# Kernel optimization log

Hardware: AMD Instinct MI355X
Metric: run time of the kernel (lower is better)

The kernel has to match this reference:

```python
import jax, jax.numpy as jnp
from jax import lax


D_MODEL = 1024
BATCH = 16
SEQ = 4096
DEPTH = 2
DEC_BATCH = 2
DEC_SEQ = 16384

GRID_W = 64
HEAD_DIM = 64
NA_HEADS = 8
RW_HEADS = 8
NA_WIDTH = NA_HEADS * HEAD_DIM
RW_WIDTH = RW_HEADS * HEAD_DIM
MIX_WIDTH = NA_WIDTH + RW_WIDTH
WIN_ROWS_MAX = 8
WIN_COLS = 16
DECAY_LORA = 64
AAA_LORA = 64
GATE_LORA = 128
N_DIR = 2
RW_COLS = 3 * RW_WIDTH + N_DIR * DECAY_LORA + N_DIR * AAA_LORA + GATE_LORA
PROJ_WIDTH = 3 * NA_WIDTH + RW_COLS
D_FF = 2816
PLE_DIM = 256
NORM_EPS = 1e-6
LNX_EPS = 64e-5
DECAY_SCALE = 0.606531


def rms_norm(x, g):
    xf = x.astype(jnp.float32)
    y = xf * lax.rsqrt(jnp.mean(xf * xf, axis=-1, keepdims=True) + NORM_EPS)
    return (y * g.astype(jnp.float32)).astype(x.dtype)


def swiglu(x, wg, wu, wd):
    return (jax.nn.silu(x @ wg) * (x @ wu)) @ wd


def centred_shift_delta(u):
    prev = jnp.pad(u[:, :-1], ((0, 0), (1, 0), (0, 0)))
    nxt = jnp.pad(u[:, 1:], ((0, 0), (0, 1), (0, 0)))
    return 0.5 * (prev + nxt) - u


def neighbourhood_attention(q, k, v, rpb):
    B, T, _ = q.shape
    rows = T // GRID_W
    wr = min(WIN_ROWS_MAX, rows)
    scale = HEAD_DIM ** -0.5

    def grid(z):
        return z.reshape(B, rows, GRID_W, NA_HEADS, HEAD_DIM)

    qg = grid(q * scale)
    kg = grid(k)
    vg = grid(v)
    col = jnp.arange(GRID_W)
    col_start = jnp.clip(col - WIN_COLS // 2, 0, GRID_W - WIN_COLS)
    col_idx = col_start[:, None] + jnp.arange(WIN_COLS)[None, :]
    col_bias_idx = col_idx - col[:, None] + (WIN_COLS - 1)

    def one_row(args):
        i, q_row = args
        row_start = jnp.clip(i - wr // 2, 0, rows - wr)
        k_rows = lax.dynamic_slice_in_dim(kg, row_start, wr, axis=1)
        v_rows = lax.dynamic_slice_in_dim(vg, row_start, wr, axis=1)
        k_win = k_rows[:, :, col_idx]
        v_win = v_rows[:, :, col_idx]
        row_bias_idx = row_start + jnp.arange(wr) - i + (WIN_ROWS_MAX - 1)
        bias = rpb[:, row_bias_idx[:, None, None], col_bias_idx[None, :, :]]
        s = jnp.einsum('bjhd,bajchd->bhjac', q_row, k_win).astype(jnp.float32)
        s = s + jnp.transpose(bias, (0, 2, 1, 3)).astype(jnp.float32)[None]
        p = jax.nn.softmax(s.reshape(B, NA_HEADS, GRID_W, wr * WIN_COLS), axis=-1)
        p = p.reshape(B, NA_HEADS, GRID_W, wr, WIN_COLS).astype(v.dtype)
        return jnp.einsum('bhjac,bajchd->bjhd', p, v_win)

    o = lax.map(one_row, (jnp.arange(rows), jnp.moveaxis(qg, 1, 0)))
    return jnp.moveaxis(o, 0, 1).reshape(B, T, NA_WIDTH)


def wkv7_scan(r, w, k, v, a, b, reverse):
    T, B, H, N = r.shape

    def step(S, inp):
        r_t, w_t, k_t, v_t, a_t, b_t = inp
        sa = jnp.einsum('bhvk,bhk->bhv', S, a_t)
        S = S * w_t[:, :, None, :] + sa[..., None] * b_t[:, :, None, :] + v_t[..., None] * k_t[:, :, None, :]
        y = jnp.einsum('bhvk,bhk->bhv', S, r_t)
        return S, y

    S0 = jnp.zeros((B, H, N, N), jnp.float32)
    _, y = lax.scan(step, S0, (r, w, k, v, a, b), reverse=reverse)
    return y


def rwkv7_bidirectional(u, mu, w0, w_up, a0, a_up, g_up, k_k, k_a, r_k, lnx_w, lnx_b):
    B, T, _ = u.shape
    out_dtype = u.dtype
    u = (u + mu * centred_shift_delta(u)).astype(jnp.float32)
    r = u[..., 0:RW_WIDTH]
    k = u[..., RW_WIDTH:2 * RW_WIDTH]
    v = u[..., 2 * RW_WIDTH:3 * RW_WIDTH]
    lo = 3 * RW_WIDTH
    w_low = [u[..., lo + d * DECAY_LORA:lo + (d + 1) * DECAY_LORA] for d in range(N_DIR)]
    lo = lo + N_DIR * DECAY_LORA
    a_low = [u[..., lo + d * AAA_LORA:lo + (d + 1) * AAA_LORA] for d in range(N_DIR)]
    lo = lo + N_DIR * AAA_LORA
    g_low = u[..., lo:lo + GATE_LORA]

    def heads(z):
        return z.reshape(B, T, RW_HEADS, HEAD_DIM)

    def tmajor(z):
        return jnp.swapaxes(z, 0, 1)

    g = jax.nn.sigmoid(g_low) @ g_up.astype(jnp.float32)
    kk = heads(k * k_k)
    kk = kk / jnp.maximum(jnp.sqrt(jnp.sum(kk * kk, axis=-1, keepdims=True)), 1e-12)
    rh = heads(r)
    vh = heads(v)
    wkv = None
    bonus = None
    for d in range(N_DIR):
        z = w0[d] + jnp.tanh(w_low[d]) @ w_up[d]
        w = jnp.exp(-DECAY_SCALE * jax.nn.sigmoid(z.astype(jnp.float32)))
        a = jax.nn.sigmoid((a0[d] + a_low[d] @ a_up[d]).astype(jnp.float32))
        kd = heads(k * (1.0 + (a - 1.0) * k_a))
        ah = heads(a)
        y = wkv7_scan(tmajor(rh), tmajor(heads(w)), tmajor(kd), tmajor(vh), tmajor(-kk), tmajor(kk * ah), reverse=(d == 1))
        y = tmajor(y)
        bd = jnp.sum(rh * kd * r_k, axis=-1, keepdims=True) * vh
        wkv = y if wkv is None else wkv + y
        bonus = bd if bonus is None else bonus + bd
    mean = jnp.mean(wkv, axis=-1, keepdims=True)
    var = jnp.mean(jnp.square(wkv - mean), axis=-1, keepdims=True)
    yn = ((wkv - mean) * lax.rsqrt(var + LNX_EPS)).reshape(B, T, RW_WIDTH) * lnx_w + lnx_b
    out = (yn + bonus.reshape(B, T, RW_WIDTH)) * g
    return out.astype(out_dtype)


def encoder_trunk(x, p, w):
    h = x
    for i in range(DEPTH):
        h = h + 0.5 * swiglu(rms_norm(h, w['ffn1_norm'][i]), w['ffn1_wg'][i], w['ffn1_wu'][i], w['ffn1_wd'][i])
        n = rms_norm(h, w['mix_norm'][i])
        proj = n @ w['w_in'][i]
        q = proj[..., 0:NA_WIDTH]
        k = proj[..., NA_WIDTH:2 * NA_WIDTH]
        v = proj[..., 2 * NA_WIDTH:3 * NA_WIDTH]
        y_na = neighbourhood_attention(q, k, v, w['na_rpb'][i])
        y_rw = rwkv7_bidirectional(proj[..., 3 * NA_WIDTH:], w['rw_mu'][i], w['rw_w0'][i], w['rw_w_up'][i],
                                   w['rw_a0'][i], w['rw_a_up'][i], w['rw_g_up'][i], w['rw_k_k'][i],
                                   w['rw_k_a'][i], w['rw_r_k'][i], w['rw_lnx_w'][i], w['rw_lnx_b'][i])
        h = h + jnp.concatenate([y_na, y_rw], axis=-1) @ w['w_out'][i]
        h = h + 0.5 * swiglu(rms_norm(h, w['ffn2_norm'][i]), w['ffn2_wg'][i], w['ffn2_wu'][i], w['ffn2_wd'][i])
        gate = jax.nn.sigmoid(rms_norm(h, w['ple_norm'][i]) @ w['ple_gate'][i])
        h = h + gate * (p[i] @ w['ple_up'][i])
    return rms_norm(h, w['final_norm'])


def setup_inputs(seed: int = 0) -> dict:
    key = jax.random.key(seed)
    ks = jax.random.split(key, 40)
    f32 = jnp.float32

    def nrm(k, shape, scale):
        return jax.random.normal(k, shape, f32) * scale

    L = DEPTH
    return {
        'x_prompt': nrm(ks[0], (BATCH, SEQ, D_MODEL), 1.0),
        'x_sample': nrm(ks[1], (DEC_BATCH, DEC_SEQ, D_MODEL), 1.0),
        'p_prompt': nrm(ks[2], (DEPTH, BATCH, SEQ, PLE_DIM), 1.0),
        'p_sample': nrm(ks[3], (DEPTH, DEC_BATCH, DEC_SEQ, PLE_DIM), 1.0),
        'ffn1_norm': 1.0 + nrm(ks[4], (L, D_MODEL), 0.05),
        'ffn1_wg': nrm(ks[5], (L, D_MODEL, D_FF), D_MODEL ** -0.5),
        'ffn1_wu': nrm(ks[6], (L, D_MODEL, D_FF), D_MODEL ** -0.5),
        'ffn1_wd': nrm(ks[7], (L, D_FF, D_MODEL), D_FF ** -0.5),
        'mix_norm': 1.0 + nrm(ks[8], (L, D_MODEL), 0.05),
        'w_in': nrm(ks[9], (L, D_MODEL, PROJ_WIDTH), D_MODEL ** -0.5),
        'na_rpb': nrm(ks[10], (L, NA_HEADS, 2 * WIN_ROWS_MAX - 1, 2 * WIN_COLS - 1), 0.5),
        'rw_mu': jax.random.uniform(ks[11], (L, RW_COLS), f32),
        'rw_w0': -1.0 + nrm(ks[12], (L, N_DIR, RW_WIDTH), 1.5),
        'rw_w_up': nrm(ks[13], (L, N_DIR, DECAY_LORA, RW_WIDTH), 0.5 * DECAY_LORA ** -0.5),
        'rw_a0': nrm(ks[14], (L, N_DIR, RW_WIDTH), 0.5),
        'rw_a_up': nrm(ks[15], (L, N_DIR, AAA_LORA, RW_WIDTH), 0.5 * AAA_LORA ** -0.5),
        'rw_g_up': nrm(ks[16], (L, GATE_LORA, RW_WIDTH), GATE_LORA ** -0.5),
        'rw_k_k': 0.85 + nrm(ks[17], (L, RW_WIDTH), 0.05),
        'rw_k_a': 1.0 + nrm(ks[18], (L, RW_WIDTH), 0.05),
        'rw_r_k': nrm(ks[19], (L, RW_HEADS, HEAD_DIM), 0.1),
        'rw_lnx_w': 1.0 + nrm(ks[20], (L, RW_WIDTH), 0.05),
        'rw_lnx_b': nrm(ks[21], (L, RW_WIDTH), 0.01),
        'w_out': nrm(ks[22], (L, MIX_WIDTH, D_MODEL), MIX_WIDTH ** -0.5),
        'ffn2_norm': 1.0 + nrm(ks[23], (L, D_MODEL), 0.05),
        'ffn2_wg': nrm(ks[24], (L, D_MODEL, D_FF), D_MODEL ** -0.5),
        'ffn2_wu': nrm(ks[25], (L, D_MODEL, D_FF), D_MODEL ** -0.5),
        'ffn2_wd': nrm(ks[26], (L, D_FF, D_MODEL), D_FF ** -0.5),
        'ple_norm': 1.0 + nrm(ks[27], (L, D_MODEL), 0.05),
        'ple_gate': nrm(ks[28], (L, D_MODEL, D_MODEL), D_MODEL ** -0.5),
        'ple_up': nrm(ks[29], (L, PLE_DIM, D_MODEL), PLE_DIM ** -0.5),
        'final_norm': 1.0 + nrm(ks[30], (D_MODEL,), 0.05),
    }


def reference(x_prompt, x_sample, p_prompt, p_sample, ffn1_norm, ffn1_wg, ffn1_wu, ffn1_wd, mix_norm, w_in,
              na_rpb, rw_mu, rw_w0, rw_w_up, rw_a0, rw_a_up, rw_g_up, rw_k_k, rw_k_a, rw_r_k, rw_lnx_w,
              rw_lnx_b, w_out, ffn2_norm, ffn2_wg, ffn2_wu, ffn2_wd, ple_norm, ple_gate, ple_up, final_norm):
    weights = dict(ffn1_norm=ffn1_norm, ffn1_wg=ffn1_wg, ffn1_wu=ffn1_wu, ffn1_wd=ffn1_wd, mix_norm=mix_norm,
                   w_in=w_in, na_rpb=na_rpb, rw_mu=rw_mu, rw_w0=rw_w0, rw_w_up=rw_w_up, rw_a0=rw_a0,
                   rw_a_up=rw_a_up, rw_g_up=rw_g_up, rw_k_k=rw_k_k, rw_k_a=rw_k_a, rw_r_k=rw_r_k,
                   rw_lnx_w=rw_lnx_w, rw_lnx_b=rw_lnx_b, w_out=w_out, ffn2_norm=ffn2_norm, ffn2_wg=ffn2_wg,
                   ffn2_wu=ffn2_wu, ffn2_wd=ffn2_wd, ple_norm=ple_norm, ple_gate=ple_gate, ple_up=ple_up,
                   final_norm=final_norm)
    y_prompt = encoder_trunk(x_prompt, p_prompt, weights)
    y_sample = encoder_trunk(x_sample, p_sample, weights)
    return (y_prompt, y_sample)
```

## Files before the change

kernel.hip:

```cpp
#include <hip/hip_runtime.h>
#include <hip/hip_cooperative_groups.h>
#include <cstdio>
#include <cstdint>
namespace cg = cooperative_groups;
#ifndef PHM
#define PHM 0xFFFF
#endif
#define PH(k) ((PHM >> (k)) & 1)

#define LAS __attribute__((address_space(3)))
typedef _Float16 h16;
typedef _Float16 h16x2 __attribute__((ext_vector_type(2)));
typedef _Float16 h16x4 __attribute__((ext_vector_type(4)));
typedef _Float16 h16x8 __attribute__((ext_vector_type(8)));
typedef _Float16 h16x8a __attribute__((ext_vector_type(8), may_alias));
typedef float f32x2 __attribute__((ext_vector_type(2)));
typedef float f32x4 __attribute__((ext_vector_type(4)));
typedef unsigned u32x2 __attribute__((ext_vector_type(2)));
typedef unsigned u32x4 __attribute__((ext_vector_type(4)));
typedef unsigned u32x4a __attribute__((ext_vector_type(4), may_alias));

constexpr int D = 1024, FF = 2816, MP = 65536, MS = 32768, M = MP + MS, TP = 4096, TS = 16384, PLE = 256;
constexpr int NPROJ = 3584;
constexpr int NTHREADS = 512, NWAVES = 8;
constexpr int LDS_BYTES = 147456;
constexpr size_t MiB = 1u << 20;
constexpr size_t WS_CTR = 256;
constexpr size_t WS_W = 1 * MiB;
constexpr size_t WS_SSA = 46 * MiB;
constexpr size_t WS_SSB = 52 * MiB;
constexpr size_t REG_P = 58 * MiB, REG_S = 682 * MiB, WS_END = 994 * MiB;
constexpr size_t OFF_H16 = 0;
constexpr size_t OFF_MIX = 2048;
constexpr size_t OFF_KNA = 4096, OFF_VNA = 5120, OFF_RR = 6144, OFF_RK = 7168, OFF_RV = 8192;
constexpr size_t OFF_LOWS = 9216;
constexpr size_t OFF_ACT = 2048;
constexpr size_t OFF_P16 = 7680;
constexpr size_t OFF_PU = 2048;
constexpr size_t OFF_H16B = 7680;
constexpr size_t OFF_YB = 0, OFF_BSC = 1024;
constexpr size_t OFF_END = 9984;
static_assert(REG_P + OFF_END * MP <= REG_S && REG_S + OFF_END * MS <= WS_END, "group regions");
__device__ __forceinline__ unsigned char* gbuf(unsigned char* ws, int g, size_t off, size_t stride) {
    const size_t reg = g ? REG_S : REG_P, rows = g ? (size_t)MS : (size_t)MP, row0 = g ? (size_t)MP : 0;
    return ws + (reg + off * rows - row0 * stride);
}
#define GB_H16(g)  ((h16*)gbuf(ws, g, OFF_H16, 2048))
#define GB_H16B(g) ((h16*)gbuf(ws, g, OFF_H16B, 2048))
#define GB_MIX(g)  ((h16*)gbuf(ws, g, OFF_MIX, 2048))
#define GB_KNA(g)  ((h16*)gbuf(ws, g, OFF_KNA, 1024))
#define GB_VNA(g)  ((h16*)gbuf(ws, g, OFF_VNA, 1024))
#define GB_RR(g)   ((h16*)gbuf(ws, g, OFF_RR, 1024))
#define GB_RK(g)   ((h16*)gbuf(ws, g, OFF_RK, 1024))
#define GB_RV(g)   ((h16*)gbuf(ws, g, OFF_RV, 1024))
#define GB_LOWS(g) ((h16*)gbuf(ws, g, OFF_LOWS, 768))
#define GB_ACT(g)  ((h16*)gbuf(ws, g, OFF_ACT, 5632))
#define GB_P16(g)  ((h16*)gbuf(ws, g, OFF_P16, 512))
#define GB_PU(g)   ((h16*)gbuf(ws, g, OFF_PU, 2048))
#define GB_YB(g)   ((h16*)gbuf(ws, g, OFF_YB, 1024))
#define GB_BSC(g)  ((float*)gbuf(ws, g, OFF_BSC, 64))
constexpr size_t W_FFN1U = 0;
constexpr size_t W_FFN1D = W_FFN1U + (size_t)5632 * 1024;
constexpr size_t W_IN = W_FFN1D + (size_t)1024 * 2816;
constexpr size_t W_OUT = W_IN + (size_t)3584 * 1024;
constexpr size_t W_FFN2U = W_OUT + (size_t)1024 * 1024;
constexpr size_t W_FFN2D = W_FFN2U + (size_t)5632 * 1024;
constexpr size_t W_GATE = W_FFN2D + (size_t)1024 * 2816;
constexpr size_t W_UP = W_GATE + (size_t)1024 * 1024;
constexpr size_t W_ENDE = W_UP + (size_t)1024 * 256;
static_assert(WS_W + W_ENDE * 2 <= WS_SSA, "weights fit");

enum { I_XP = 0, I_XS, I_PP, I_PS, I_F1N, I_F1G, I_F1U, I_F1D, I_MIXN, I_WIN, I_RPB, I_MU, I_W0, I_WUP, I_A0, I_AUP, I_GUP, I_KK, I_KA, I_RK, I_LNW, I_LNB,
       I_WOUT, I_F2N, I_F2G, I_F2U, I_F2D, I_PLEN, I_PLEG, I_PLEU, I_FINAL, N_IN };
struct Args { const float* in[N_IN]; float* out; unsigned char* ws; };

__device__ __forceinline__ float wave_sum(float v) {
#pragma unroll
    for (int o = 1; o < 64; o <<= 1) v += __shfl_xor(v, o);
    return v;
}
__device__ __forceinline__ unsigned pk2h(float a, float b) { h16x2 p = {(h16)a, (h16)b}; return __builtin_bit_cast(unsigned, p); }
__device__ __forceinline__ h16x2 as_h2(unsigned u) { return __builtin_bit_cast(h16x2, u); }
__device__ __forceinline__ float dot2h(unsigned a, h16x2 b, float c) { return __builtin_amdgcn_fdot2(as_h2(a), b, c, false); }
__device__ __forceinline__ float dot8(u32x4 a, u32x4 b, float c) { const unsigned a0 = a[0], a1 = a[1], a2 = a[2], a3 = a[3], b0 = b[0], b1 = b[1], b2 = b[2], b3 = b[3];
    c = __builtin_amdgcn_fdot2(as_h2(a0), as_h2(b0), c, false); c = __builtin_amdgcn_fdot2(as_h2(a1), as_h2(b1), c, false); c = __builtin_amdgcn_fdot2(as_h2(a2), as_h2(b2), c, false); c = __builtin_amdgcn_fdot2(as_h2(a3), as_h2(b3), c, false); return c; }
__device__ __forceinline__ float dot8w(u32x4 a, h16x2 w0, h16x2 w1, h16x2 w2, h16x2 w3, float c) { const unsigned a0 = a[0], a1 = a[1], a2 = a[2], a3 = a[3];
    c = __builtin_amdgcn_fdot2(as_h2(a0), w0, c, false); c = __builtin_amdgcn_fdot2(as_h2(a1), w1, c, false); c = __builtin_amdgcn_fdot2(as_h2(a2), w2, c, false); c = __builtin_amdgcn_fdot2(as_h2(a3), w3, c, false); return c; }
__device__ __forceinline__ float fma_mix_lo(float p, unsigned v, float o) { asm("v_fma_mix_f32 %0, %1, %2, %0 op_sel_hi:[0,1,0]" : "+v"(o) : "v"(p), "v"(v)); return o; }
__device__ __forceinline__ float fma_mix_hi(float p, unsigned v, float o) { asm("v_fma_mix_f32 %0, %1, %2, %0 op_sel:[0,1,0] op_sel_hi:[0,1,0]" : "+v"(o) : "v"(p), "v"(v)); return o; }
__device__ __forceinline__ float sigmoidf_(float x) { return __builtin_amdgcn_rcpf(1.0f + __expf(-x)); }
__device__ __forceinline__ float row_rstd(const float* ss, int row) {
    const f32x4* p = (const f32x4*)(ss + (size_t)row * 16);
    const f32x4 a = p[0], b = p[1], c = p[2], d = p[3];
    const float s = ((a.x + a.y) + (a.z + a.w)) + ((b.x + b.y) + (b.z + b.w)) + ((c.x + c.y) + (c.z + c.w)) + ((d.x + d.y) + (d.z + d.w));
    return __builtin_amdgcn_rsqf(s * (1.0f / 1024.0f) + 1e-6f);
}
template <int CTRL> __device__ __forceinline__ float dpp_f(float v) { return __builtin_bit_cast(float, __builtin_amdgcn_update_dpp(0, __builtin_bit_cast(int, v), CTRL, 0xF, 0xF, true)); }
__device__ __forceinline__ float row16_sum(float v) {
    v += dpp_f<0xB1>(v);
    v += dpp_f<0x4E>(v);
    v += dpp_f<0x141>(v);
    v += dpp_f<0x140>(v);
    return v;
}
__device__ __forceinline__ void grid_sync(cg::grid_group& grid) {
    asm volatile("s_waitcnt vmcnt(0) lgkmcnt(0)" ::: "memory"); grid.sync();
    __builtin_amdgcn_fence(__ATOMIC_ACQUIRE, "agent"); asm volatile("s_waitcnt vmcnt(0)" ::: "memory"); }

namespace pg8 {
constexpr int BM = 256, BK = 64, HALF = 128, HTB = HALF * BK * 2, STAGE_BYTES = 8 * HTB, NXCD = 8, WGM = 8;
__host__ __device__ __forceinline__ int lds_byte(int r, int c) { const int st = (r >> 4) * 2 + (c >> 5), rr = r & 15, cc = c & 31, ob = rr * 64 + cc * 2; return st * 1024 + (ob ^ (((ob >> 9) & 1) << 5)); }
__host__ __device__ __forceinline__ void stage_rc(int b, int& R, int& C) { const int st = b / 1024, sb = b % 1024, swz = sb ^ (((sb >> 9) & 1) << 5); R = (st >> 1) * 16 + swz / 64; C = (st & 1) * 32 + (swz % 64) / 2; }
__host__ __device__ __forceinline__ int perm32(int rho) { const int n = rho >> 4, i = rho & 15; return 8 * (i >> 2) + 4 * n + (i & 3); }
struct Unit { int pm, pn; };
struct Gemm { const h16* A; const h16* Bt; int M, N, K, lda; };
struct StaticOrder {
    int nM, nN, nwg, G, c, pm0;
    __device__ void init(int M_, int N_, int G_, int c_, int pm0_) { nM = M_ / BM; nN = N_ / BM; nwg = nM * nN; G = G_; c = c_; pm0 = pm0_; }
    __device__ bool next(int i, Unit& u) const {
        const long L = (long)i * G + c; if (L >= nwg) return false;
        int wgid = (int)L; { const int q = nwg / NXCD, r = nwg % NXCD, xcd = wgid % NXCD, off = wgid / NXCD; wgid = (xcd < r ? xcd * (q + 1) : r * (q + 1) + (xcd - r) * q) + off; }
        const int nig = WGM * nN, gid = wgid / nig, fm = gid * WGM, gsz = (nM - fm) < WGM ? (nM - fm) : WGM;
        u.pm = pm0 + fm + ((wgid % nig) % gsz); u.pn = (wgid % nig) / gsz; return true;
    }
};
typedef f32x4 Acc[2][2][4][2];

template <class Epi>
__device__ __forceinline__ void gemm_phase(LAS unsigned char* lds, const Gemm g, const StaticOrder& S, const Epi& E, const int tid) {
    const int wid = __builtin_amdgcn_readfirstlane(tid >> 6), lane = tid & 63, wr = wid >> 2, wc = wid & 3, fr = lane & 15, fq = lane >> 4;
    const int K = g.K, nt = K / BK, lda = g.lda;
    unsigned voffA[2], voffB[2];
#pragma unroll
    for (int i = 0; i < 2; ++i) { int R, C; stage_rc(tid * 16 + i * 8192, R, C); const int Rb = Epi::PERM ? ((R & ~31) + perm32(R & 31)) : R;
        voffA[i] = (unsigned)(R * lda + C) * 2u; voffB[i] = (unsigned)(Rb * K + C) * 2u; }
    const size_t kstep = (size_t)(BK * 2);
    const size_t hstepA = (size_t)HALF * lda * 2, hstepB = (size_t)HALF * K * 2;
    const size_t tstepA = 2 * hstepA, tstepB = 2 * hstepB;
    const unsigned ldsw = (unsigned)wid * 1024u;
    const int aoff = lds_byte(wr * 64 + fr, fq * 8), boff = lds_byte(wc * 32 + fr, fq * 8);
#define PG8_SA(b, h) (((b) * 2 + (h)) * HTB)
#define PG8_SB(b, h) ((4 + (b) * 2 + (h)) * HTB)
#define PG8_STAGE(bufoff, gbase, voff) do { _Pragma("unroll") for (int _i = 0; _i < 2; ++_i) \
        __builtin_amdgcn_global_load_lds((const unsigned*)((const char*)(gbase) + (voff)[_i]), (LAS unsigned*)(lds + (bufoff) + ldsw + _i * 8192), 16, 0, 0); } while (0)
#define PG8_LDA(dst, b, h) do { _Pragma("unroll") for (int m = 0; m < 4; ++m) _Pragma("unroll") for (int k = 0; k < 2; ++k) dst[m][k] = *(const LAS h16x8*)(lds + PG8_SA(b, h) + aoff + m * 2048 + k * 1024); } while (0)
#define PG8_LDB(dst, b, h) do { _Pragma("unroll") for (int n = 0; n < 2; ++n) _Pragma("unroll") for (int k = 0; k < 2; ++k) dst[n][k] = *(const LAS h16x8*)(lds + PG8_SB(b, h) + boff + n * 2048 + k * 1024); } while (0)
#define PG8_MMA(ai, bj, At, Bt) do { __builtin_amdgcn_s_setprio(1); _Pragma("unroll") for (int m = 0; m < 4; ++m) _Pragma("unroll") for (int n = 0; n < 2; ++n) _Pragma("unroll") for (int k = 0; k < 2; ++k) \
        acc[ai][bj][m][n] = __builtin_amdgcn_mfma_f32_16x16x32_f16(Bt[n][k], At[m][k], acc[ai][bj][m][n], 0, 0, 0); __builtin_amdgcn_s_setprio(0); } while (0)
#define PG8_WAIT_V(n) asm volatile("s_waitcnt vmcnt(" #n ")" ::: "memory")
#define PG8_WAIT_L(n) asm volatile("s_waitcnt lgkmcnt(" #n ")" ::: "memory")
#define PG8_BAR __builtin_amdgcn_s_barrier()
#define PG8_SCHED __builtin_amdgcn_sched_barrier(0)
    Unit cur, nxt; int ui = 0;
    if (!S.next(0, cur)) return;
    f32x4 acc[2][2][4][2];
#pragma unroll
    for (int a = 0; a < 2; ++a)
#pragma unroll
        for (int b = 0; b < 2; ++b)
#pragma unroll
            for (int m = 0; m < 4; ++m)
#pragma unroll
                for (int n = 0; n < 2; ++n) acc[a][b][m][n] = (f32x4){0.f, 0.f, 0.f, 0.f};
    h16x8 At[4][2], B0[2][2], B1[2][2];
    const char* cA = (const char*)g.A + (size_t)cur.pm * tstepA; const char* cB = (const char*)g.Bt + (size_t)cur.pn * tstepB;
    PG8_STAGE(PG8_SB(0, 0), cB, voffB); PG8_STAGE(PG8_SB(0, 1), cB + hstepB, voffB); PG8_STAGE(PG8_SA(0, 0), cA, voffA); PG8_STAGE(PG8_SA(0, 1), cA + hstepA, voffA);
    if (wr == 1) PG8_BAR;
    PG8_WAIT_V(2); PG8_BAR;
    PG8_STAGE(PG8_SB(1, 0), cB + kstep, voffB); PG8_STAGE(PG8_SA(1, 0), cA + kstep, voffA); PG8_STAGE(PG8_SB(1, 1), cB + hstepB + kstep, voffB);
    PG8_WAIT_V(6); PG8_BAR;
    for (;;) {
        const bool has_next = S.next(ui + 1, nxt);
        const char* nA = has_next ? (const char*)g.A + (size_t)nxt.pm * tstepA : cA; const char* nB = has_next ? (const char*)g.Bt + (size_t)nxt.pn * tstepB : cB;
        for (int t = 0; t < nt; t += 2) {
            const bool last = (t == nt - 2);
            const char* a1 = cA + (size_t)(t + 1) * kstep;
            const char* a2 = last ? nA : cA + (size_t)(t + 2) * kstep; const char* b2 = last ? nB : cB + (size_t)(t + 2) * kstep;
            const char* a3 = a2 + kstep; const char* b3 = b2 + kstep;
// ... 52 lines not shown
                    for (int j = 0; j < 4; ++j) { const float gg = acc[ai][0][m][n][j] * rs, uu = acc[ai][1][m][n][j] * rs; o[n * 4 + j] = gg * sigmoidf_(gg) * uu; }
                u32x4 w; w.x = pk2h(o[0], o[1]); w.y = pk2h(o[2], o[3]); w.z = pk2h(o[4], o[5]); w.w = pk2h(o[6], o[7]);
                *(u32x4*)(O + (size_t)row * FF + col0) = w;
            }
    }
};
struct EpiResid {
    static constexpr bool PERM = false;
    const float* res_p; const float* res_s; float* out; h16* o16; float* ss; float alpha;
    __device__ __forceinline__ void operator()(const Acc& acc, const Unit& u, int wr, int wc, int fr, int fq) const {
        const int row0 = u.pm * BM + wr * 64 + fr, col0 = u.pn * BM + wc * 32 + 4 * fq;
        const float* res = (u.pm * BM < MP) ? res_p : res_s;
#pragma unroll
        for (int ai = 0; ai < 2; ++ai)
#pragma unroll
            for (int m = 0; m < 4; ++m) {
                const int row = row0 + ai * HALF + m * 16; const size_t off = (size_t)row * D + col0; float sq = 0.f;
#pragma unroll
                for (int bj = 0; bj < 2; ++bj)
#pragma unroll
                    for (int n = 0; n < 2; ++n) { const size_t o = off + bj * HALF + n * 16; const f32x4 r = *(const f32x4*)(res + o); const f32x4 v = r + acc[ai][bj][m][n] * alpha;
                        *(f32x4*)(out + o) = v; u32x2 w; w.x = pk2h(v.x, v.y); w.y = pk2h(v.z, v.w); *(u32x2*)(o16 + o) = w; sq += (v.x * v.x + v.y * v.y) + (v.z * v.z + v.w * v.w); }
                sq += __shfl_xor(sq, 16); sq += __shfl_xor(sq, 32);
                if (fq == 0) ss[(size_t)row * 16 + u.pn * 4 + wc] = sq;
                asm volatile("" ::: "memory");
            }
    }
};
struct EpiProj {
    static constexpr bool PERM = true;
    h16* mix; h16* kna; size_t bufstep; h16* lows; const float* ss;
    __device__ __forceinline__ void operator()(const Acc& acc, const Unit& u, int wr, int wc, int fr, int fq) const {
        const int pn = u.pn; h16* base; int ldc, c0; float sc = 1.f; int nbj = 2;
        if (pn < 2) { base = mix; ldc = 1024; c0 = pn * 256; sc = 0.125f; }
        else if (pn < 12) { base = kna + (size_t)((pn - 2) >> 1) * bufstep; ldc = 512; c0 = ((pn - 2) & 1) * 256; }
        else { base = lows; ldc = 384; c0 = (pn - 12) * 256; if (pn == 13) nbj = 1; }
        const int row0 = u.pm * BM + wr * 64 + fr, col0 = c0 + wc * 32 + 8 * fq;
#pragma unroll
        for (int ai = 0; ai < 2; ++ai)
#pragma unroll
            for (int m = 0; m < 4; ++m) {
                const int row = row0 + ai * HALF + m * 16; const float rs = row_rstd(ss, row) * sc;
#pragma unroll
                for (int bj = 0; bj < 2; ++bj) if (bj < nbj) {
                    const f32x4 v0 = acc[ai][bj][m][0] * rs, v1 = acc[ai][bj][m][1] * rs;
                    u32x4 w; w.x = pk2h(v0.x, v0.y); w.y = pk2h(v0.z, v0.w); w.z = pk2h(v1.x, v1.y); w.w = pk2h(v1.z, v1.w);
                    *(u32x4*)(base + (size_t)row * ldc + col0 + bj * HALF) = w; }
            }
    }
};
struct EpiPU {
    static constexpr bool PERM = true;
    h16* O;
    __device__ __forceinline__ void operator()(const Acc& acc, const Unit& u, int wr, int wc, int fr, int fq) const {
        const int row0 = u.pm * BM + wr * 64 + fr, col0 = u.pn * BM + wc * 32 + 8 * fq;
#pragma unroll
        for (int ai = 0; ai < 2; ++ai)
#pragma unroll
            for (int m = 0; m < 4; ++m) {
                const int row = row0 + ai * HALF + m * 16;
#pragma unroll
                for (int bj = 0; bj < 2; ++bj) {
                    const f32x4 v0 = acc[ai][bj][m][0], v1 = acc[ai][bj][m][1];
                    u32x4 w; w.x = pk2h(v0.x, v0.y); w.y = pk2h(v0.z, v0.w); w.z = pk2h(v1.x, v1.y); w.w = pk2h(v1.z, v1.w);
                    *(u32x4*)(O + (size_t)row * D + col0 + bj * HALF) = w; }
            }
    }
};
struct EpiPle {
    static constexpr bool PERM = false;
    float* out; h16* o16; float* ssw; const float* ssr; const h16* pu;
    __device__ __forceinline__ void operator()(const Acc& acc, const Unit& u, int wr, int wc, int fr, int fq) const {
        const int row0 = u.pm * BM + wr * 64 + fr, col0 = u.pn * BM + wc * 32 + 4 * fq;
#pragma unroll
        for (int ai = 0; ai < 2; ++ai)
#pragma unroll
            for (int m = 0; m < 4; ++m) {
                const int row = row0 + ai * HALF + m * 16; const size_t off = (size_t)row * D + col0; float sq = 0.f; const float rs = row_rstd(ssr, row);
#pragma unroll
                for (int bj = 0; bj < 2; ++bj)
#pragma unroll
                    for (int n = 0; n < 2; ++n) { const size_t o = off + bj * HALF + n * 16; const f32x4 r = *(const f32x4*)(out + o); const h16x4 p = *(const h16x4*)(pu + o);
                        const f32x4 a = acc[ai][bj][m][n] * rs; f32x4 v;
                        v.x = r.x + sigmoidf_(a.x) * (float)p.x; v.y = r.y + sigmoidf_(a.y) * (float)p.y; v.z = r.z + sigmoidf_(a.z) * (float)p.z; v.w = r.w + sigmoidf_(a.w) * (float)p.w;
                        *(f32x4*)(out + o) = v; u32x2 w; w.x = pk2h(v.x, v.y); w.y = pk2h(v.z, v.w); *(u32x2*)(o16 + o) = w; sq += (v.x * v.x + v.y * v.y) + (v.z * v.z + v.w * v.w); }
                sq += __shfl_xor(sq, 16); sq += __shfl_xor(sq, 32);
                if (fq == 0) ssw[(size_t)row * 16 + u.pn * 4 + wc] = sq;
                asm volatile("" ::: "memory");
            }
    }
};
}

__device__ __forceinline__ void convert_matrix(const float* W, int K, int N, const float* gamma, h16* WT, int mode, LAS float* scr, int gw, int NGW, int lane) {
    const int nblk = N / 32, nitems = (K / 64) * nblk;
    for (int item = gw; item < nitems; item += NGW) {
        const int kb = item / nblk, nb = item % nblk, k0 = 64 * kb, n0 = 32 * nb;
        const int drow0 = (mode == 0) ? n0 : ((n0 >> 7) * 256 + (n0 & 127) + (mode == 2 ? 128 : 0));
#pragma unroll 8
        for (int i = 0; i < 32; ++i) { const int kk = 2 * i + (lane >> 5); float v = W[(size_t)(k0 + kk) * N + n0 + (lane & 31)]; if (gamma) v *= gamma[k0 + kk]; scr[kk * 33 + (lane & 31)] = v; }
        asm volatile("s_waitcnt lgkmcnt(0)" ::: "memory");
        const int c = lane & 7;
#pragma unroll
        for (int j = 0; j < 4; ++j) { const int n = (lane >> 3) + 8 * j; const LAS float* s = scr + (8 * c) * 33 + n;
            u32x4 o; o.x = pk2h(s[0 * 33], s[1 * 33]); o.y = pk2h(s[2 * 33], s[3 * 33]); o.z = pk2h(s[4 * 33], s[5 * 33]); o.w = pk2h(s[6 * 33], s[7 * 33]);
            *(u32x4*)(WT + (size_t)(drow0 + n) * K + k0 + 8 * c) = o; }
        asm volatile("s_waitcnt lgkmcnt(0)" ::: "memory");
    }
}

__device__ __forceinline__ void phase_convert(const Args& a, int layer, LAS unsigned char* lds, int tid, int lane, int wave, int bid, int G) {
    LAS float* scr = (LAS float*)(lds + wave * 16384);
    const int gw = bid * NWAVES + wave, NGW = G * NWAVES;
    h16* W = (h16*)(a.ws + WS_W);
    const size_t l = (size_t)layer;
    convert_matrix(a.in[I_F1G] + l * D * FF, D, FF, a.in[I_F1N] + l * D, W + W_FFN1U, 1, scr, gw, NGW, lane);
    convert_matrix(a.in[I_F1U] + l * D * FF, D, FF, a.in[I_F1N] + l * D, W + W_FFN1U, 2, scr, gw, NGW, lane);
    convert_matrix(a.in[I_F1D] + l * FF * D, FF, D, nullptr, W + W_FFN1D, 0, scr, gw, NGW, lane);
    convert_matrix(a.in[I_WIN] + l * D * 3456, D, 3456, a.in[I_MIXN] + l * D, W + W_IN, 0, scr, gw, NGW, lane);
    convert_matrix(a.in[I_WOUT] + l * D * D, D, D, nullptr, W + W_OUT, 0, scr, gw, NGW, lane);
    convert_matrix(a.in[I_F2G] + l * D * FF, D, FF, a.in[I_F2N] + l * D, W + W_FFN2U, 1, scr, gw, NGW, lane);
    convert_matrix(a.in[I_F2U] + l * D * FF, D, FF, a.in[I_F2N] + l * D, W + W_FFN2U, 2, scr, gw, NGW, lane);
    convert_matrix(a.in[I_F2D] + l * FF * D, FF, D, nullptr, W + W_FFN2D, 0, scr, gw, NGW, lane);
    convert_matrix(a.in[I_PLEG] + l * D * D, D, D, a.in[I_PLEN] + l * D, W + W_GATE, 0, scr, gw, NGW, lane);
    convert_matrix(a.in[I_PLEU] + l * PLE * D, PLE, D, nullptr, W + W_UP, 0, scr, gw, NGW, lane);
    { u32x4* z = (u32x4*)(W + W_IN + (size_t)3456 * 1024); const int n16 = 128 * 1024 * 2 / 16;
      for (int i = bid * NTHREADS + tid; i < n16; i += G * NTHREADS) z[i] = (u32x4){0u, 0u, 0u, 0u}; }
    if (layer == 0) {
        unsigned char* ws = a.ws; h16* Hp = GB_H16B(0); h16* Hs = GB_H16B(1); float* ss = (float*)(a.ws + WS_SSB);
        for (int m = gw; m < M; m += NGW) {
            h16* H = (m < MP) ? Hp : Hs;
            const float* xr = (m < MP) ? a.in[I_XP] + (size_t)m * D : a.in[I_XS] + (size_t)(m - MP) * D;
            const f32x4* x4 = (const f32x4*)xr + lane; float s = 0.f;
            u32x2* o = (u32x2*)(H + (size_t)m * D) + lane;
#pragma unroll
            for (int j = 0; j < 4; ++j) { const f32x4 v = x4[64 * j]; s += (v.x * v.x + v.y * v.y) + (v.z * v.z + v.w * v.w); u32x2 w; w.x = pk2h(v.x, v.y); w.y = pk2h(v.z, v.w); o[64 * j] = w; }
            s = wave_sum(s);
            if (lane < 16) ss[(size_t)m * 16 + lane] = (lane == 0) ? s : 0.f;
        }
    }
}

__device__ __forceinline__ void convert_p(const Args& a, int layer, int g, int nb, int cb, int tid) {
    unsigned char* ws = a.ws; const int rows = g ? MS : MP, row0 = g ? MP : 0;
    u32x2* o = (u32x2*)(GB_P16(g) + (size_t)row0 * PLE);
    const f32x4* p = (const f32x4*)((g ? a.in[I_PS] + (size_t)layer * MS * PLE : a.in[I_PP] + (size_t)layer * MP * PLE));
    const int N4 = rows * PLE / 4;
    for (int i = cb * NTHREADS + tid; i < N4; i += nb * NTHREADS) { const f32x4 v = p[i]; u32x2 w; w.x = pk2h(v.x, v.y); w.y = pk2h(v.z, v.w); o[i] = w; }
}

constexpr int NA_PITCH = 144;
constexpr int NA_VOFF = 512 * NA_PITCH;
constexpr int NA_PP = 67;
__device__ __forceinline__ void na_item(const Args& a, int layer, int item, LAS unsigned char* lds, int tid, int lane, int wave) {
    int tok0, i, rows;
    if (item < 1024) { tok0 = (item >> 6) * TP; i = item & 63; rows = 64; } else { const int it2 = item - 1024; tok0 = MP + (it2 >> 8) * TS; i = it2 & 255; rows = 256; }
    int rs = i - 4; rs = rs < 0 ? 0 : (rs > rows - 8 ? rows - 8 : rs);
    unsigned char* ws = a.ws; const int g = item < 1024 ? 0 : 1;
    h16* MIX = GB_MIX(g); const h16* KNA = GB_KNA(g); const h16* VNA = GB_VNA(g);
    const float* rpb = a.in[I_RPB] + (size_t)layer * 8 * 15 * 31;
    const int wtok0 = tok0 + rs * 64;
    const int j = lane, aw = wave;
    const int tokq = tok0 + i * 64 + j;
    int cs = j - 8; cs = cs < 0 ? 0 : (cs > 48 ? 48 : cs);
    u32x4 kreg[8], vreg[8];
    const size_t kvoff = (size_t)(wtok0 + (tid >> 3)) * 512 + (tid & 7) * 8;
#pragma unroll
    for (int it = 0; it < 8; ++it) { kreg[it] = *(const u32x4*)(KNA + kvoff + (size_t)it * (64 * 512)); vreg[it] = *(const u32x4*)(VNA + kvoff + (size_t)it * (64 * 512)); }
#pragma unroll 1
    for (int h = 0; h < 8; ++h) {
#pragma unroll
        for (int it = 0; it < 8; ++it) { const int key = (tid >> 3) + 64 * it, ch = tid & 7;
            *(LAS u32x4*)(lds + key * NA_PITCH + ch * 16) = kreg[it]; *(LAS u32x4*)(lds + NA_VOFF + key * NA_PITCH + ch * 16) = vreg[it]; }
        u32x4 qv[8];
#pragma unroll
        for (int c = 0; c < 8; ++c) qv[c] = *(const u32x4*)(MIX + (size_t)tokq * 1024 + h * 64 + c * 8);
        float sc[16];
        { const float* bias = rpb + ((size_t)h * 15 + (rs + aw - i + 7)) * 31 + (cs - j + 15);
#pragma unroll
          for (int c = 0; c < 16; ++c) sc[c] = bias[c]; }
        __syncthreads();
        if (h + 1 < 8) {
#pragma unroll
            for (int it = 0; it < 8; ++it) { kreg[it] = *(const u32x4*)(KNA + kvoff + (size_t)it * (64 * 512) + (h + 1) * 64); vreg[it] = *(const u32x4*)(VNA + kvoff + (size_t)it * (64 * 512) + (h + 1) * 64); }
        }
#pragma unroll
        for (int c = 0; c < 16; ++c) {
            const LAS unsigned char* kp = lds + (aw * 64 + cs + c) * NA_PITCH; float s = sc[c];
#pragma unroll
            for (int c8 = 0; c8 < 8; ++c8) { const u32x4 kk = *(const LAS u32x4*)(kp + c8 * 16); s = dot8(qv[c8], kk, s); }
            sc[c] = s;
        }
        float mx = sc[0];
#pragma unroll
        for (int c = 1; c < 16; ++c) mx = fmaxf(mx, sc[c]);
        float l = 0.f;
#pragma unroll
        for (int c = 0; c < 16; ++c) { sc[c] = __expf(sc[c] - mx); l += sc[c]; }
        float o[64];
#pragma unroll
        for (int d = 0; d < 64; ++d) o[d] = 0.f;
#pragma unroll
        for (int c = 0; c < 16; ++c) {
            const LAS unsigned char* vp = lds + NA_VOFF + (aw * 64 + cs + c) * NA_PITCH; const float p = sc[c];
#pragma unroll
            for (int c8 = 0; c8 < 8; ++c8) { const u32x4 vv = *(const LAS u32x4*)(vp + c8 * 16);
#pragma unroll
                for (int e = 0; e < 4; ++e) { const unsigned ve = vv[e]; o[c8 * 8 + 2 * e] = fma_mix_lo(p, ve, o[c8 * 8 + 2 * e]); o[c8 * 8 + 2 * e + 1] = fma_mix_hi(p, ve, o[c8 * 8 + 2 * e + 1]); } }
            asm volatile("" ::: "memory");
        }
        __syncthreads();
        LAS float* part = (LAS float*)lds + (size_t)(aw * 64 + j) * NA_PP;
#pragma unroll
        for (int d = 0; d < 64; ++d) part[d] = o[d];
        part[64] = mx; part[65] = l;
        __syncthreads();
        {
            const int jq = tid & 63, e8 = tid >> 6;
            float mw[8], M_ = -3.0e38f;
#pragma unroll
            for (int w = 0; w < 8; ++w) { mw[w] = ((const LAS float*)lds)[(size_t)(w * 64 + jq) * NA_PP + 64]; M_ = fmaxf(M_, mw[w]); }
            float L = 0.f, ov[8];
#pragma unroll
            for (int e = 0; e < 8; ++e) ov[e] = 0.f;
#pragma unroll
            for (int w = 0; w < 8; ++w) { const float f = __expf(mw[w] - M_); const LAS float* pw = (const LAS float*)lds + (size_t)(w * 64 + jq) * NA_PP; L += f * pw[65];
#pragma unroll
                for (int e = 0; e < 8; ++e) ov[e] += f * pw[e8 * 8 + e]; }
            const float inv = 1.0f / L;
            u32x4 w4; w4.x = pk2h(ov[0] * inv, ov[1] * inv); w4.y = pk2h(ov[2] * inv, ov[3] * inv); w4.z = pk2h(ov[4] * inv, ov[5] * inv); w4.w = pk2h(ov[6] * inv, ov[7] * inv);
            *(u32x4*)(MIX + (size_t)(tok0 + i * 64 + jq) * 1024 + h * 64 + e8 * 8) = w4;
        }
        __syncthreads();
    }
}

__device__ __forceinline__ float shiftmix(const h16* base, size_t stride, int t, int T, float mu) {
    const float c = (float)base[0];
    const float p = (t > 0) ? (float)*(base - stride) : 0.f;
    const float n = (t < T - 1) ? (float)*(base + stride) : 0.f;
    return c + mu * (0.5f * (p + n) - c);
}
constexpr int SC_CH = 32;
constexpr int SC_OPB = SC_CH * 6 * 64 * 4;
constexpr int SC_YOFF = 2 * SC_OPB;
constexpr int SC_YB = SC_CH * 64 * 4;
constexpr int SC_XOFF = SC_YOFF + 2 * SC_YB;
constexpr int SC_ZOFF = SC_XOFF + 8192;
static_assert(SC_ZOFF + 4 * 4096 <= LDS_BYTES, "scan LDS");
__device__ __forceinline__ float wave_sum_fast(float v) {
    v = row16_sum(v);
    { const auto r = __builtin_amdgcn_permlane16_swap(__builtin_bit_cast(unsigned, v), __builtin_bit_cast(unsigned, v), false, false);
      const unsigned r0 = r[0], r1 = r[1]; v = __builtin_bit_cast(float, r0) + __builtin_bit_cast(float, r1); }
    { const auto r = __builtin_amdgcn_permlane32_swap(__builtin_bit_cast(unsigned, v), __builtin_bit_cast(unsigned, v), false, false);
      const unsigned r0 = r[0], r1 = r[1]; v = __builtin_bit_cast(float, r0) + __builtin_bit_cast(float, r1); }
    return v;
}
__device__ __forceinline__ float mix3(h16 p, h16 c, h16 n, float mu) { const float cf = (float)c; return cf + mu * (0.5f * ((float)p + (float)n) - cf); }
struct ScanWin { float r[10], k[10], v[10], wl[10], al[10]; };
__device__ __forceinline__ float mix3f(float p, float c, float n, float mu) { return c + mu * (0.5f * (p + n) - c); }
template <int R>
__device__ __forceinline__ void scan_flush(LAS unsigned char* lds, int cf, int pw, int lane, int d, int T, int tok0, int h, int rowbase, h16* Yf, h16* Yb) {
    const LAS float* yb = (const LAS float*)(lds + SC_YOFF + (cf & 1) * SC_YB);
    const int s = pw * 8 + (lane >> 3); const int g = cf * SC_CH + s; const int t = d ? (T - 1 - g) : g;
    if (R == 4) {
        const int r8 = (lane & 7) * 8;
        const f32x4 y0 = *(const LAS f32x4*)(yb + s * 64 + r8), y1 = *(const LAS f32x4*)(yb + s * 64 + r8 + 4);
        u32x4 w4; w4.x = pk2h(y0.x, y0.y); w4.y = pk2h(y0.z, y0.w); w4.z = pk2h(y1.x, y1.y); w4.w = pk2h(y1.z, y1.w);
        if (d == 0) *(u32x4*)(Yf + (size_t)(tok0 + t) * 1024 + 512 + h * 64 + r8) = w4; else *(u32x4*)(Yb + (size_t)(tok0 + t) * 512 + h * 64 + r8) = w4;
    } else {
        const int r4 = (lane & 7) * 4;
        const f32x4 y0 = *(const LAS f32x4*)(yb + s * 32 + r4);
        u32x2 w2; w2.x = pk2h(y0.x, y0.y); w2.y = pk2h(y0.z, y0.w);
        if (d == 0) *(u32x2*)(Yf + (size_t)(tok0 + t) * 1024 + 512 + h * 64 + rowbase + r4) = w2; else *(u32x2*)(Yb + (size_t)(tok0 + t) * 512 + h * 64 + rowbase + r4) = w2;
    }
}
template <int R>
__device__ __forceinline__ void scan_item(const Args& a, int layer, int q, int rowhalf, LAS unsigned char* lds, int tid, int lane, int wave) {
    int tok0, T, h, d;
    if (q < 32) { tok0 = MP + (q >> 4) * TS; T = TS; h = (q >> 1) & 7; d = q & 1; } else { const int q2 = q - 32; tok0 = (q2 >> 4) * TP; T = TP; h = (q2 >> 1) & 7; d = q2 & 1; }
    const int nch = T / SC_CH, rowbase = rowhalf * 16 * R;
    unsigned char* ws = a.ws; const int g = q < 32 ? 1 : 0;
    const h16* RR = GB_RR(g); const h16* RK = GB_RK(g); const h16* RV = GB_RV(g); const h16* LOWS = GB_LOWS(g);
    h16* Yf = GB_MIX(g); h16* Yb = GB_YB(g); float* BSC = GB_BSC(g);
    const size_t l = (size_t)layer;
    if (wave >= 4) {
        const int pw = wave - 4, j = lane, col = h * 64 + j;
        const float* mu = a.in[I_MU] + l * 1920;
        const float mu_r = mu[col], mu_k = mu[512 + col], mu_v = mu[1024 + col], mu_wl = mu[1536 + d * 64 + j], mu_al = mu[1536 + 128 + d * 64 + j];
        const float k_k = a.in[I_KK][l * 512 + col], k_a = a.in[I_KA][l * 512 + col], r_k = a.in[I_RK][l * 512 + col];
        const float w0 = a.in[I_W0][(l * 2 + d) * 512 + col], a0 = a.in[I_A0][(l * 2 + d) * 512 + col];
        h16x8 bw[4][2], ba[4][2];
        { const int n = lane & 15, kg = lane >> 4;
          const float* wu = a.in[I_WUP] + ((l * 2 + d) * 64 + 8 * kg) * 512 + h * 64 + n; const float* au = a.in[I_AUP] + ((l * 2 + d) * 64 + 8 * kg) * 512 + h * 64 + n;
#pragma unroll
          for (int ks = 0; ks < 2; ++ks) {
#pragma unroll
              for (int e = 0; e < 8; ++e) {
                  const float w_0 = wu[0], w_1 = wu[16], w_2 = wu[32], w_3 = wu[48], a_0 = au[0], a_1 = au[16], a_2 = au[32], a_3 = au[48];
                  wu += 512; au += 512; asm volatile("" : "+v"(wu), "+v"(au));
                  bw[0][ks][e] = (h16)w_0; bw[1][ks][e] = (h16)w_1; bw[2][ks][e] = (h16)w_2; bw[3][ks][e] = (h16)w_3;
                  ba[0][ks][e] = (h16)a_0; ba[1][ks][e] = (h16)a_1; ba[2][ks][e] = (h16)a_2; ba[3][ks][e] = (h16)a_3; }
              wu += 24 * 512; au += 24 * 512; asm volatile("" : "+v"(wu), "+v"(au)); } }
        LAS float* zl = (LAS float*)(lds + SC_ZOFF + pw * 4096);
        LAS unsigned char* xsb = lds + SC_XOFF + pw * 2048;
        ScanWin cur, nxt;
#define SCAN_LOAD_WIN(W_, cp_) do { const int g0_ = (cp_) * SC_CH + pw * 8; \
            _Pragma("unroll") for (int w = 0; w < 10; ++w) { const int tt = d ? (T - 1 - g0_) + 1 - w : g0_ - 1 + w; const bool ok = (tt >= 0) && (tt < T); const size_t tok = (size_t)(tok0 + (ok ? tt : 0)); \
                const h16 z_ = (h16)0.f; const h16 r_ = RR[tok * 512 + col], k_ = RK[tok * 512 + col], v_ = RV[tok * 512 + col], wl_ = LOWS[tok * 384 + d * 64 + j], al_ = LOWS[tok * 384 + 128 + d * 64 + j]; \
                W_.r[w] = (float)(ok ? r_ : z_); W_.k[w] = (float)(ok ? k_ : z_); W_.v[w] = (float)(ok ? v_ : z_); W_.wl[w] = (float)(ok ? wl_ : z_); W_.al[w] = (float)(ok ? al_ : z_); } } while (0)
        SCAN_LOAD_WIN(cur, 0);
        for (int c = -1; c < nch; ++c) {
            if (c >= 1) scan_flush<R>(lds, c - 1, pw, lane, d, T, tok0, h, rowbase, Yf, Yb);
            if (c + 1 < nch) {
                const int cp = c + 1; LAS float* op = (LAS float*)(lds + (cp & 1) * SC_OPB);
                if (c + 2 < nch) SCAN_LOAD_WIN(nxt, c + 2);
#pragma unroll
                for (int s8 = 0; s8 < 8; ++s8) {
                    const float wl = mix3f(cur.wl[s8], cur.wl[s8 + 1], cur.wl[s8 + 2], mu_wl);
                    const float al = mix3f(cur.al[s8], cur.al[s8 + 1], cur.al[s8 + 2], mu_al);
                    const float e2 = __expf(2.0f * wl); const float th = 1.0f - 2.0f * __builtin_amdgcn_rcpf(e2 + 1.0f);
                    LAS h16* xs = (LAS h16*)(xsb + s8 * 256);
                    xs[j] = (h16)th; xs[64 + j] = (h16)al;
                }
                {
                    const LAS unsigned char* xr = xsb + (lane & 7) * 256 + (lane >> 4) * 16;
                    const h16x8 xw0 = *(const LAS h16x8a*)(xr), xw1 = *(const LAS h16x8a*)(xr + 64), xa0 = *(const LAS h16x8a*)(xr + 128), xa1 = *(const LAS h16x8a*)(xr + 192);
                    f32x4 accw[4], acca[4];
#pragma unroll
                    for (int nt = 0; nt < 4; ++nt) {
                        accw[nt] = __builtin_amdgcn_mfma_f32_16x16x32_f16(xw0, bw[nt][0], (f32x4){0.f, 0.f, 0.f, 0.f}, 0, 0, 0);
                        accw[nt] = __builtin_amdgcn_mfma_f32_16x16x32_f16(xw1, bw[nt][1], accw[nt], 0, 0, 0);
                        acca[nt] = __builtin_amdgcn_mfma_f32_16x16x32_f16(xa0, ba[nt][0], (f32x4){0.f, 0.f, 0.f, 0.f}, 0, 0, 0);
                        acca[nt] = __builtin_amdgcn_mfma_f32_16x16x32_f16(xa1, ba[nt][1], acca[nt], 0, 0, 0); }
                    if (lane < 32) {
                        LAS float* zw = zl + (4 * (lane >> 4)) * 64 + (lane & 15);
#pragma unroll
                        for (int nt = 0; nt < 4; ++nt)
#pragma unroll
                            for (int r = 0; r < 4; ++r) { zw[r * 64 + 16 * nt] = accw[nt][r]; zw[512 + r * 64 + 16 * nt] = acca[nt][r]; }
                    }
                }
#pragma unroll
                for (int s8 = 0; s8 < 8; ++s8) {
                    const int s = pw * 8 + s8; const int g = cp * SC_CH + s; const int t = d ? (T - 1 - g) : g; const size_t tok = (size_t)(tok0 + t);
                    const float rr = mix3f(cur.r[s8], cur.r[s8 + 1], cur.r[s8 + 2], mu_r);
                    const float kk0 = mix3f(cur.k[s8], cur.k[s8 + 1], cur.k[s8 + 2], mu_k);
                    const float vv = mix3f(cur.v[s8], cur.v[s8 + 1], cur.v[s8 + 2], mu_v);
                    const float z = w0 + zl[s8 * 64 + j], az = a0 + zl[512 + s8 * 64 + j];
                    const float wdec = __expf(-0.606531f * sigmoidf_(z)); const float av = sigmoidf_(az);
                    float kk = kk0 * k_k; const float n2 = wave_sum_fast(kk * kk); kk = kk * __builtin_amdgcn_rsqf(fmaxf(n2, 1e-24f));
                    const float kd = kk0 * (1.0f + (av - 1.0f) * k_a); const float bb = kk * av;
                    const float bs = wave_sum_fast(rr * kd * r_k);
                    if (lane == 0 && rowhalf == 0) BSC[(tok * 8 + h) * 2 + d] = bs;
                    LAS float* o = op + s * 384 + j;
                    o[0] = -kk; o[64] = wdec; o[128] = bb; o[192] = kd; o[256] = rr; o[320] = vv;
                }
                cur = nxt;
            }
            __syncthreads();
        }
        scan_flush<R>(lds, nch - 1, pw, lane, d, T, tok0, h, rowbase, Yf, Yb);
#undef SCAN_LOAD_WIN
    } else {
        constexpr int RL = R / 2;
        const int ri = lane >> 3, ci = lane & 7;
        const int yrow = wave * 8 * RL + ri * RL, vrow = rowbase + yrow;
        f32x2 S[RL][4];
// ... 221 lines not shown
```

Before: 17.76 ms.

## Compute neighbourhood-attention scores and PV with MFMA tiles instead of scalar dots

Replaces the per-lane scalar dot8 QK and fma_mix PV loops in the neighbourhood-attention item with 32x32x16 f16 MFMA instructions. Each wave computes a full 64-key by 64-query score block and masks out keys outside each query's 16-column window. It stages the relative-position bias row in a small extra LDS region and uses permlane32 swaps for the row max and sum. This trades wasted MFMA work on masked keys and strided LDS gathers for V fragments against removing heavy scalar ALU work.

```diff
diff --git a/kernel.hip b/kernel.hip
--- a/kernel.hip
+++ b/kernel.hip
@@ -16,6 +16,7 @@
 typedef _Float16 h16x8a __attribute__((ext_vector_type(8), may_alias));
 typedef float f32x2 __attribute__((ext_vector_type(2)));
 typedef float f32x4 __attribute__((ext_vector_type(4)));
+typedef float f32x16 __attribute__((ext_vector_type(16)));
 typedef unsigned u32x2 __attribute__((ext_vector_type(2)));
 typedef unsigned u32x4 __attribute__((ext_vector_type(4)));
 typedef unsigned u32x4a __attribute__((ext_vector_type(4), may_alias));
@@ -23,7 +24,7 @@
 constexpr int D = 1024, FF = 2816, MP = 65536, MS = 32768, M = MP + MS, TP = 4096, TS = 16384, PLE = 256;
 constexpr int NPROJ = 3584;
 constexpr int NTHREADS = 512, NWAVES = 8;
-constexpr int LDS_BYTES = 147456;
+constexpr int LDS_BYTES = 151552;
 constexpr size_t MiB = 1u << 20;
 constexpr size_t WS_CTR = 256;
 constexpr size_t WS_W = 1 * MiB;
@@ -382,6 +383,7 @@
 constexpr int NA_PITCH = 144;
 constexpr int NA_VOFF = 512 * NA_PITCH;
 constexpr int NA_PP = 67;
+constexpr int NA_BTOFF = 2 * 512 * NA_PITCH;
 __device__ __forceinline__ void na_item(const Args& a, int layer, int item, LAS unsigned char* lds, int tid, int lane, int wave) {
     int tok0, i, rows;
     if (item < 1024) { tok0 = (item >> 6) * TP; i = item & 63; rows = 64; } else { const int it2 = item - 1024; tok0 = MP + (it2 >> 8) * TS; i = it2 & 255; rows = 256; }
@@ -393,6 +395,9 @@
     const int j = lane, aw = wave;
     const int tokq = tok0 + i * 64 + j;
     int cs = j - 8; cs = cs < 0 ? 0 : (cs > 48 ? 48 : cs);
+    const int l31 = lane & 31, half = lane >> 5;
+    LAS float* bt = (LAS float*)(lds + NA_BTOFF) + wave * 128;
+    bt[lane] = 0.f; bt[64 + lane] = 0.f;
     u32x4 kreg[8], vreg[8];
     const size_t kvoff = (size_t)(wtok0 + (tid >> 3)) * 512 + (tid & 7) * 8;
 #pragma unroll
@@ -402,48 +407,92 @@
 #pragma unroll
         for (int it = 0; it < 8; ++it) { const int key = (tid >> 3) + 64 * it, ch = tid & 7;
             *(LAS u32x4*)(lds + key * NA_PITCH + ch * 16) = kreg[it]; *(LAS u32x4*)(lds + NA_VOFF + key * NA_PITCH + ch * 16) = vreg[it]; }
-        u32x4 qv[8];
-#pragma unroll
-        for (int c = 0; c < 8; ++c) qv[c] = *(const u32x4*)(MIX + (size_t)tokq * 1024 + h * 64 + c * 8);
-        float sc[16];
-        { const float* bias = rpb + ((size_t)h * 15 + (rs + aw - i + 7)) * 31 + (cs - j + 15);
-#pragma unroll
-          for (int c = 0; c < 16; ++c) sc[c] = bias[c]; }
+        h16x8 qf[2][4];
+#pragma unroll
+        for (int nt = 0; nt < 2; ++nt)
+#pragma unroll
+            for (int ks = 0; ks < 4; ++ks) qf[nt][ks] = *(const h16x8*)(MIX + (size_t)(tok0 + i * 64 + l31 + 32 * nt) * 1024 + h * 64 + 16 * ks + 8 * half);
+        if (lane < 31) bt[48 + lane] = rpb[((size_t)h * 15 + (rs + aw - i + 7)) * 31 + lane];
         __syncthreads();
         if (h + 1 < 8) {
 #pragma unroll
             for (int it = 0; it < 8; ++it) { kreg[it] = *(const u32x4*)(KNA + kvoff + (size_t)it * (64 * 512) + (h + 1) * 64); vreg[it] = *(const u32x4*)(VNA + kvoff + (size_t)it * (64 * 512) + (h + 1) * 64); }
         }
-#pragma unroll
-        for (int c = 0; c < 16; ++c) {
-            const LAS unsigned char* kp = lds + (aw * 64 + cs + c) * NA_PITCH; float s = sc[c];
-#pragma unroll
-            for (int c8 = 0; c8 < 8; ++c8) { const u32x4 kk = *(const LAS u32x4*)(kp + c8 * 16); s = dot8(qv[c8], kk, s); }
-            sc[c] = s;
-        }
-        float mx = sc[0];
-#pragma unroll
-        for (int c = 1; c < 16; ++c) mx = fmaxf(mx, sc[c]);
-        float l = 0.f;
-#pragma unroll
-        for (int c = 0; c < 16; ++c) { sc[c] = __expf(sc[c] - mx); l += sc[c]; }
-        float o[64];
-#pragma unroll
-        for (int d = 0; d < 64; ++d) o[d] = 0.f;
-#pragma unroll
-        for (int c = 0; c < 16; ++c) {
-            const LAS unsigned char* vp = lds + NA_VOFF + (aw * 64 + cs + c) * NA_PITCH; const float p = sc[c];
-#pragma unroll
-            for (int c8 = 0; c8 < 8; ++c8) { const u32x4 vv = *(const LAS u32x4*)(vp + c8 * 16);
-#pragma unroll
-                for (int e = 0; e < 4; ++e) { const unsigned ve = vv[e]; o[c8 * 8 + 2 * e] = fma_mix_lo(p, ve, o[c8 * 8 + 2 * e]); o[c8 * 8 + 2 * e + 1] = fma_mix_hi(p, ve, o[c8 * 8 + 2 * e + 1]); } }
-            asm volatile("" ::: "memory");
-        }
+        f32x16 acc[2][2];
+#pragma unroll
+        for (int mt = 0; mt < 2; ++mt)
+#pragma unroll
+            for (int nt = 0; nt < 2; ++nt)
+#pragma unroll
+                for (int r = 0; r < 16; ++r) acc[mt][nt][r] = 0.f;
+#pragma unroll
+        for (int mt = 0; mt < 2; ++mt)
+#pragma unroll
+            for (int ks = 0; ks < 4; ++ks) {
+                const h16x8 kf = *(const LAS h16x8*)(lds + (aw * 64 + 32 * mt + l31) * NA_PITCH + (16 * ks + 8 * half) * 2);
+                acc[mt][0] = __builtin_amdgcn_mfma_f32_32x32x16_f16(kf, qf[0][ks], acc[mt][0], 0, 0, 0);
+                acc[mt][1] = __builtin_amdgcn_mfma_f32_32x32x16_f16(kf, qf[1][ks], acc[mt][1], 0, 0, 0);
+            }
+        float mxq[2], lq[2];
+#pragma unroll
+        for (int nt = 0; nt < 2; ++nt) {
+            const int qc = l31 + 32 * nt; int csq = qc - 8; csq = csq < 0 ? 0 : (csq > 48 ? 48 : csq);
+            const int dlt = 4 * half - csq;
+            const LAS float* bq = bt + (48 + 15 + 4 * half - qc - 32);
+            float m = -3.0e38f;
+#pragma unroll
+            for (int mt = 0; mt < 2; ++mt)
+#pragma unroll
+                for (int r = 0; r < 16; ++r) { const int kr = (r & 3) + 8 * (r >> 2) + 32 * mt;
+                    const float sv = acc[mt][nt][r] + bq[32 + kr]; const bool ok = (unsigned)(dlt + kr) < 16u; const float sm = ok ? sv : -1.0e30f; acc[mt][nt][r] = sm; m = fmaxf(m, sm); }
+            { const auto sw = __builtin_amdgcn_permlane32_swap(__builtin_bit_cast(unsigned, m), __builtin_bit_cast(unsigned, m), false, false); const unsigned s0 = sw[0], s1 = sw[1]; m = fmaxf(__builtin_bit_cast(float, s0), __builtin_bit_cast(float, s1)); }
+            float l = 0.f;
+#pragma unroll
+            for (int mt = 0; mt < 2; ++mt)
+#pragma unroll
+                for (int r = 0; r < 16; ++r) { const float p = __expf(acc[mt][nt][r] - m); acc[mt][nt][r] = p; l += p; }
+            { const auto sw = __builtin_amdgcn_permlane32_swap(__builtin_bit_cast(unsigned, l), __builtin_bit_cast(unsigned, l), false, false); const unsigned s0 = sw[0], s1 = sw[1]; l = __builtin_bit_cast(float, s0) + __builtin_bit_cast(float, s1); }
+            mxq[nt] = m; lq[nt] = l;
+        }
+        h16x8 pf[2][2][2];
+#pragma unroll
+        for (int kt = 0; kt < 2; ++kt)
+#pragma unroll
+            for (int nt = 0; nt < 2; ++nt)
+#pragma unroll
+                for (int sx = 0; sx < 2; ++sx)
+#pragma unroll
+                    for (int e = 0; e < 8; ++e) pf[kt][nt][sx][e] = (h16)acc[kt][nt][8 * sx + e];
+        f32x16 o[2][2];
+#pragma unroll
+        for (int dm = 0; dm < 2; ++dm)
+#pragma unroll
+            for (int nt = 0; nt < 2; ++nt)
+#pragma unroll
+                for (int r = 0; r < 16; ++r) o[dm][nt][r] = 0.f;
+#pragma unroll
+        for (int dm = 0; dm < 2; ++dm)
+#pragma unroll
+            for (int kt = 0; kt < 2; ++kt)
+#pragma unroll
+                for (int sx = 0; sx < 2; ++sx) {
+                    h16x8 vf;
+                    const LAS unsigned char* vb = lds + NA_VOFF + (aw * 64 + 32 * kt + 16 * sx + 4 * half) * NA_PITCH + (l31 + 32 * dm) * 2;
+#pragma unroll
+                    for (int e = 0; e < 8; ++e) vf[e] = *(const LAS h16*)(vb + ((e & 3) + 8 * (e >> 2)) * NA_PITCH);
+                    o[dm][0] = __builtin_amdgcn_mfma_f32_32x32x16_f16(vf, pf[kt][0][sx], o[dm][0], 0, 0, 0);
+                    o[dm][1] = __builtin_amdgcn_mfma_f32_32x32x16_f16(vf, pf[kt][1][sx], o[dm][1], 0, 0, 0);
+                }
         __syncthreads();
-        LAS float* part = (LAS float*)lds + (size_t)(aw * 64 + j) * NA_PP;
-#pragma unroll
-        for (int d = 0; d < 64; ++d) part[d] = o[d];
-        part[64] = mx; part[65] = l;
+#pragma unroll
+        for (int nt = 0; nt < 2; ++nt) {
+            LAS float* part = (LAS float*)lds + (size_t)(aw * 64 + l31 + 32 * nt) * NA_PP;
+#pragma unroll
+            for (int dm = 0; dm < 2; ++dm)
+#pragma unroll
+                for (int r = 0; r < 16; ++r) part[(r & 3) + 8 * (r >> 2) + 4 * half + 32 * dm] = o[dm][nt][r];
+            if (half == 0) { part[64] = mxq[nt]; part[65] = lq[nt]; }
+        }
         __syncthreads();
         {
             const int jq = tid & 63, e8 = tid >> 6;
```

Result: no change. 17.59 ms (-1.0%).
